# Optimization experiments

Hardware: AMD Instinct MI355X
Metric: run time of the kernel (lower is better)

The kernel has to match this reference:

```python
"""Hybrid decoder layer: parallel head groups (Hymba-style) of a causal multi-scale pooling mixer,
an S5 diagonal state-space mixer and a 4-head cross-attention into memory tokens, all fed by one
combined input projection, each branch SiLU-gated (Mamba-style), concatenated into one output
projection, wrapped in sandwich RMSNorm (Gemma-2 style).

Inputs:  x   (BATCH, SEQ, D_MODEL) float32 residual stream
         mem (BATCH, N_MEM, D_MODEL) float32 memory tokens
         per-layer parameters stacked along a leading DEPTH axis
Output:  (BATCH, SEQ, D_MODEL)
"""
import math
import jax, jax.numpy as jnp
from jax import lax

D_MODEL = 1024
BATCH = 32
SEQ = 2048
DEPTH = 1

MIX_W = D_MODEL
POOL_W = (3 * D_MODEL) // 8
SSM_W = (3 * D_MODEL) // 8
ATT_W = D_MODEL - POOL_W - SSM_W
IN_W = 2 * MIX_W
POOL_WINDOWS = (2, 4, 8, 16)
POOL_GROUPS = len(POOL_WINDOWS)
POOL_GW = POOL_W // POOL_GROUPS
SSM_GROUP = 16
SSM_NG = SSM_W // SSM_GROUP
SSM_N = 64
DT_MIN = 1e-3
DT_MAX = 1e-1
N_MEM = 256
MEM_HEADS = 4
MEM_HD = ATT_W // MEM_HEADS
EPS = 1e-6


def rmsnorm(x, g):
    xf = x.astype(jnp.float32)
    xf = xf * lax.rsqrt(jnp.mean(xf * xf, axis=-1, keepdims=True) + EPS)
    return (xf * g.astype(jnp.float32)).astype(x.dtype)


def pool_mixer(u, w_pool, pool_scale):
    """Causal multi-scale average pooling minus identity, per-group linear map, per-channel scale.
    u: (B, L, POOL_W)"""
    b, l, _ = u.shape
    uf = u.astype(jnp.float32)
    cs0 = jnp.concatenate([jnp.zeros((b, 1, POOL_W), jnp.float32), jnp.cumsum(uf, axis=1)], axis=1)
    pos = jnp.arange(1, l + 1, dtype=jnp.float32)[None, :, None]
    outs = []
    for gi, w in enumerate(POOL_WINDOWS):
        sl = slice(gi * POOL_GW, (gi + 1) * POOL_GW)
        c = cs0[..., sl]
        lower = jnp.concatenate([jnp.zeros((b, w - 1, POOL_GW), jnp.float32), c[:, :l - w + 1]], axis=1)
        mean = (c[:, 1:] - lower) / jnp.minimum(pos, float(w))
        outs.append(jnp.einsum('blc,cd->bld', mean - uf[..., sl], w_pool[gi].astype(jnp.float32)))
    y = jnp.concatenate(outs, axis=-1) * pool_scale.astype(jnp.float32)
    return y.astype(u.dtype)


def _ssm_combine(e1, e2):
    a1, b1 = e1
    a2, b2 = e2
    return a1 * a2, a2 * b1 + b2


def s5_mixer(u, a_re, a_im, log_dt, b_re, b_im, c_re, c_im, d_skip, w_glu):
    """S5 complex-diagonal MIMO SSM per channel group, ZOH discretisation, parallel scan, GLU.
    u: (B, L, SSM_W)"""
    bsz, l, _ = u.shape
    f32 = jnp.float32
    uf = u.astype(f32).reshape(bsz, l, SSM_NG, SSM_GROUP)
    lam = lax.complex(a_re.astype(f32), a_im.astype(f32))
    dt = jnp.exp(log_dt.astype(f32))[:, None]
    lam_bar = jnp.exp(lam * dt)
    b_mat = lax.complex(b_re.astype(f32), b_im.astype(f32))
    c_mat = lax.complex(c_re.astype(f32), c_im.astype(f32))
    b_bar = ((lam_bar - 1.0) / lam)[..., None] * b_mat
    bu = jnp.einsum('blgc,gnc->blgn', uf.astype(jnp.complex64), b_bar)
    lam_all = jnp.broadcast_to(lam_bar, bu.shape)
    _, hs = lax.associative_scan(_ssm_combine, (lam_all, bu), axis=1)
    y = jnp.einsum('blgn,gcn->blgc', hs, c_mat).real + d_skip.astype(f32).reshape(SSM_NG, SSM_GROUP) * uf
    y = jax.nn.gelu(y.reshape(bsz, l, SSM_W))
    z = y @ w_glu.astype(f32)
    out = z[..., :SSM_W] * jax.nn.sigmoid(z[..., SSM_W:])
    return out.astype(u.dtype)


def memory_attention(q, mem, g_mem, w_kv):
    """4-head cross-attention from every position into the fixed memory tokens.
    q: (B, L, ATT_W), mem: (B, N_MEM, D_MODEL)"""
    bsz, l, _ = q.shape
    m = rmsnorm(mem, g_mem)
    kv = m @ w_kv
    k = kv[..., :ATT_W].reshape(bsz, -1, MEM_HEADS, MEM_HD).astype(jnp.float32)
    v = kv[..., ATT_W:].reshape(bsz, -1, MEM_HEADS, MEM_HD).astype(jnp.float32)
    qh = q.reshape(bsz, l, MEM_HEADS, MEM_HD).astype(jnp.float32)
    s = jnp.einsum('blhd,bmhd->bhlm', qh, k) * (MEM_HD ** -0.5)
    p = jax.nn.softmax(s, axis=-1)
    o = jnp.einsum('bhlm,bmhd->blhd', p, v).reshape(bsz, l, ATT_W)
    return o.astype(q.dtype)


def setup_inputs(seed: int = 0) -> dict:
    key = jax.random.key(seed)
    ks = jax.random.split(key, 20)
    f32 = jnp.float32
    nrm = lambda k, shape, s: jax.random.normal(k, shape, f32) * s
    n_idx = jnp.arange(SSM_N, dtype=f32)
    a_re = -0.5 + nrm(ks[5], (DEPTH, SSM_NG, SSM_N), 1e-2)
    a_im = math.pi * n_idx[None, None, :] + nrm(ks[6], (DEPTH, SSM_NG, SSM_N), 1e-2)
    log_dt = jax.random.uniform(ks[7], (DEPTH, SSM_NG), f32, math.log(DT_MIN), math.log(DT_MAX))
    return {
        "x": nrm(ks[0], (BATCH, SEQ, D_MODEL), 1.0),
        "mem": nrm(ks[1], (BATCH, N_MEM, D_MODEL), 1.0),
        "g_pre": 1.0 + nrm(ks[2], (DEPTH, D_MODEL), 0.02),
        "w_in": nrm(ks[3], (DEPTH, D_MODEL, IN_W), D_MODEL ** -0.5),
        "w_pool": nrm(ks[4], (DEPTH, POOL_GROUPS, POOL_GW, POOL_GW), POOL_GW ** -0.5),
        "pool_scale": 1.0 + nrm(ks[8], (DEPTH, POOL_W), 0.02),
        "a_re": a_re,
        "a_im": a_im,
        "log_dt": log_dt,
        "b_re": nrm(ks[9], (DEPTH, SSM_NG, SSM_N, SSM_GROUP), (2 * SSM_GROUP) ** -0.5),
        "b_im": nrm(ks[10], (DEPTH, SSM_NG, SSM_N, SSM_GROUP), (2 * SSM_GROUP) ** -0.5),
        "c_re": nrm(ks[11], (DEPTH, SSM_NG, SSM_GROUP, SSM_N), (2 * SSM_N) ** -0.5),
        "c_im": nrm(ks[12], (DEPTH, SSM_NG, SSM_GROUP, SSM_N), (2 * SSM_N) ** -0.5),
        "d_skip": nrm(ks[13], (DEPTH, SSM_W), 1.0),
        "w_glu": nrm(ks[14], (DEPTH, SSM_W, 2 * SSM_W), SSM_W ** -0.5),
        "g_mem": 1.0 + nrm(ks[15], (DEPTH, D_MODEL), 0.02),
        "w_kv": nrm(ks[16], (DEPTH, D_MODEL, 2 * ATT_W), D_MODEL ** -0.5),
        "w_out": nrm(ks[17], (DEPTH, MIX_W, D_MODEL), MIX_W ** -0.5),
        "g_post": 1.0 + nrm(ks[18], (DEPTH, D_MODEL), 0.02),
    }


def reference(x, mem, g_pre, w_in, w_pool, pool_scale, a_re, a_im, log_dt, b_re, b_im,
              c_re, c_im, d_skip, w_glu, g_mem, w_kv, w_out, g_post):
    for i in range(DEPTH):
        h = rmsnorm(x, g_pre[i])
        proj = h @ w_in[i]
        val, gate = proj[..., :MIX_W], proj[..., MIX_W:]
        u_pool = val[..., :POOL_W]
        u_ssm = val[..., POOL_W:POOL_W + SSM_W]
        q = val[..., POOL_W + SSM_W:]
        y_pool = pool_mixer(u_pool, w_pool[i], pool_scale[i])
        y_ssm = s5_mixer(u_ssm, a_re[i], a_im[i], log_dt[i], b_re[i], b_im[i],
                         c_re[i], c_im[i], d_skip[i], w_glu[i])
        y_att = memory_attention(q, mem, g_mem[i], w_kv[i])
        y = jnp.concatenate([y_pool, y_ssm, y_att], axis=-1) * jax.nn.silu(gate)
        out = y @ w_out[i]
        x = x + rmsnorm(out, g_post[i])
    return x
```

## Files before the change

### kernel.hip

```cpp
#include <hip/hip_runtime.h>
#include <hip/hip_cooperative_groups.h>
#include <cstdio>
#include <cstdint>
namespace cg = cooperative_groups;

#ifndef ONE_LAUNCH
#define ONE_LAUNCH 1
#endif

#define LAS __attribute__((address_space(3)))
typedef unsigned short bf16_t;
typedef short bf16x8 __attribute__((ext_vector_type(8)));
typedef float f32x4 __attribute__((ext_vector_type(4)));
typedef unsigned u32x4 __attribute__((ext_vector_type(4)));
typedef unsigned u32x2 __attribute__((ext_vector_type(2)));

constexpr int NB = 32, SEQ = 2048, DM = 1024, NTOK = NB * SEQ;
constexpr int POOLW = 384, SSMW = 384, ATTW = 256, INW = 2048;
constexpr int NG = 24, SN = 64, SG = 16;
constexpr int CT = 32, NCH = SEQ / CT, NRC = NB * NCH;
constexpr int UK = CT * SG;
constexpr int UROW = NG * 640 + 64;
constexpr int NMEM = 256, NH = 4, HD = 64;
constexpr float EPS = 1e-6f;
// ... 210 lines not shown
                    const int row = u.pm * BM + ai * HALF + wr * 64 + m * 16 + fr, b = row >> 8, mm = row & 255;
                    const f32x4 v0 = acc[ai][bj][m][0], v1 = acc[ai][bj][m][1];
                    if (u.pn == 0) *(u32x4*)(KB + ((size_t)(b * NH + hh) * NMEM + mm) * HD + d0) = pack8(v0, v1);
                    else { bf16_t* p = VT + ((size_t)(b * NH + hh) * HD + d0) * NMEM + mm;
#pragma unroll
                        for (int j = 0; j < 4; ++j) { p[j * NMEM] = f2bf(v0[j]); p[(4 + j) * NMEM] = f2bf(v1[j]); } }
                }
        }
    }
};
struct EpiS2 {
    static constexpr bool PERM = true;
    bf16_t* YB;
    __device__ __forceinline__ void operator()(const Acc& acc, const Unit& u, int wr, int wc, int fr, int fq) const {
#pragma unroll
        for (int bj = 0; bj < 2; ++bj) {
            const int j0 = u.pn * BM + 128 * bj + 32 * wc + 8 * fq, t = j0 >> 4, cp = j0 & 15;
#pragma unroll
            for (int ai = 0; ai < 2; ++ai)
#pragma unroll
                for (int m = 0; m < 4; ++m) {
                    const int row = u.pm * BM + ai * HALF + wr * 64 + m * 16 + fr;
                    f32x4 v0 = acc[ai][bj][m][0], v1 = acc[ai][bj][m][1];
#pragma unroll
                    for (int j = 0; j < 4; ++j) { v0[j] = gelu_tanh_f(v0[j]); v1[j] = gelu_tanh_f(v1[j]); }
                    *(u32x4*)(YB + ((size_t)row * CT + t) * SSMW + u.aux * SG + cp) = pack8(v0, v1);
                }
        }
    }
};
struct EpiGlu {
    static constexpr bool PERM = true;
    const bf16_t* PROJ; bf16_t* GB;
    __device__ __forceinline__ void operator()(const Acc& acc, const Unit& u, int wr, int wc, int fr, int fq) const {
        const int jj0 = (u.pn * BM + 32 * wc + 8 * fq) >> 1;
        const unsigned row0 = (unsigned)(u.pm * BM + wr * 64 + fr);
        const unsigned goff0 = (row0 * INW + 1024 + 384 + jj0) * 2u, ooff0 = (row0 * DM + 384 + jj0) * 2u;
#pragma unroll
        for (int ai = 0; ai < 2; ++ai)
#pragma unroll
            for (int m = 0; m < 4; ++m) {
                const unsigned goff = goff0 + (unsigned)(ai * HALF + m * 16) * INW * 2u, ooff = ooff0 + (unsigned)(ai * HALF + m * 16) * DM * 2u;
#pragma unroll
                for (int bj = 0; bj < 2; ++bj) {
                    const f32x4 z1 = acc[ai][bj][m][0], z2 = acc[ai][bj][m][1];
                    const u32x2 sg = *(const u32x2*)((const char*)PROJ + (goff + 128u * bj));
                    const float o0 = z1[0] * sigmoid_f(z2[0]) * bf_lo(sg.x), o1 = z1[1] * sigmoid_f(z2[1]) * bf_hi(sg.x);
                    const float o2 = z1[2] * sigmoid_f(z2[2]) * bf_lo(sg.y), o3 = z1[3] * sigmoid_f(z2[3]) * bf_hi(sg.y);
                    u32x2 w; w.x = cvt_pk_bf16(o0, o1); w.y = cvt_pk_bf16(o2, o3);
                    *(u32x2*)((char*)GB + (ooff + 128u * bj)) = w;
                }
                asm volatile("" ::: "memory");
            }
    }
};
struct EpiOut {
    static constexpr bool PERM = true;
    bf16_t* OB; float* SSQ;
    __device__ __forceinline__ void operator()(const Acc& acc, const Unit& u, int wr, int wc, int fr, int fq) const {
#pragma unroll
        for (int ai = 0; ai < 2; ++ai)
#pragma unroll
            for (int m = 0; m < 4; ++m) {
                const int row = u.pm * BM + ai * HALF + wr * 64 + m * 16 + fr;
                float s = 0.f;
#pragma unroll
                for (int bj = 0; bj < 2; ++bj) {
                    const int col0 = u.pn * BM + 128 * bj + 32 * wc + 8 * fq;
                    const f32x4 v0 = acc[ai][bj][m][0], v1 = acc[ai][bj][m][1];
                    s += (v0[0] * v0[0] + v0[1] * v0[1]) + (v0[2] * v0[2] + v0[3] * v0[3]) + (v1[0] * v1[0] + v1[1] * v1[1]) + (v1[2] * v1[2] + v1[3] * v1[3]);
                    *(u32x4*)(OB + (size_t)row * DM + col0) = pack8(v0, v1);
                }
                s += __shfl_xor(s, 16); s += __shfl_xor(s, 32);
                if (fq == 0) SSQ[(size_t)row * 16 + u.pn * 4 + wc] = s;
            }
    }
};
}


#define XB_TMO      128
#define XB_XCNT(j)  (256  + 64 * (j))
#define XB_XSUB(j)  (1280 + 64 * (j))
#define XB_XGEN(j)  (2304 + 64 * (j))
#define XB_TOP      3328
#define XB_TOPGEN   3392
#define XCD_BAR_WORDS 3456
#define XB_SPIN_CAP (1u << 18)
__device__ __forceinline__ unsigned xb_ld(unsigned* p)              { return __hip_atomic_load(p, __ATOMIC_RELAXED, __HIP_MEMORY_SCOPE_AGENT); }
__device__ __forceinline__ unsigned xb_add(unsigned* p, unsigned v) { return __hip_atomic_fetch_add(p, v, __ATOMIC_RELAXED, __HIP_MEMORY_SCOPE_AGENT); }
__device__ __forceinline__ unsigned xb_xcc_id() { return (unsigned)__builtin_amdgcn_s_getreg((3 << 11) | 20) & 0xFu; }
#define XB_SPIN(cond, bar) do { unsigned _sp = 0; while (cond) { __builtin_amdgcn_s_sleep(1); \
    if ((++_sp & 255u) == 0u) { if (xb_ld(&(bar)[XB_TMO])) break; if (_sp > XB_SPIN_CAP) { atomicAdd(&(bar)[XB_TMO], 1u); break; } } } } while (0)
struct XcdBarrier { unsigned* bar; unsigned x; volatile LAS unsigned* st; };
__device__ __forceinline__ XcdBarrier xcd_barrier_post(unsigned* bar, volatile LAS unsigned* st) {
    XcdBarrier b; b.bar = bar; b.x = xb_xcc_id(); b.st = st;
    if (threadIdx.x == 0) (void)xb_add(&bar[XB_XCNT(b.x)], 1u);
    return b;
}
__device__ __forceinline__ void xcd_barrier_complete(unsigned* bar, unsigned x, unsigned& nloc, unsigned& nx) {
    const unsigned G = gridDim.x * gridDim.y * gridDim.z;
    unsigned sum, cnt, mine, sp = 0u;
    for (;;) {
        sum = 0u; cnt = 0u; mine = 0u;
#pragma unroll
        for (unsigned j = 0; j < 16; ++j) { const unsigned c = xb_ld(&bar[XB_XCNT(j)]); sum += c; cnt += (c > 0u) ? 1u : 0u; mine = (j == x) ? c : mine; }
        if (sum == G) break;
        __builtin_amdgcn_s_sleep(1);
        if ((++sp & 255u) == 0u) { if (xb_ld(&bar[XB_TMO])) break; if (sp > XB_SPIN_CAP) { atomicAdd(&bar[XB_TMO], 1u); break; } }
    }
    nloc = mine > 0u ? mine : 1u; nx = cnt > 0u ? cnt : 1u;
}
__device__ __forceinline__ void xcd_barrier(const XcdBarrier& b) {
    asm volatile("s_waitcnt vmcnt(0)" ::: "memory");
    __syncthreads();
    if (threadIdx.x == 0) {
        unsigned* bar = b.bar;
        __builtin_amdgcn_s_waitcnt(0);
        unsigned nloc = b.st[0], nx = b.st[1];
        if (nloc == 0u) { xcd_barrier_complete(bar, b.x, nloc, nx); b.st[0] = nloc; b.st[1] = nx; }
        const unsigned old = xb_add(&bar[XB_XSUB(b.x)], 1u);
        const unsigned gen = old / nloc;
        if (old + 1u == (gen + 1u) * nloc) {
            __builtin_amdgcn_fence(__ATOMIC_RELEASE, "agent");
            asm volatile("s_waitcnt vmcnt(0)" ::: "memory");
            const unsigned og = xb_add(&bar[XB_TOP], 1u);
            const unsigned tg = og / nx;
            if (og + 1u == (tg + 1u) * nx) xb_add(&bar[XB_TOPGEN], 1u);
            else XB_SPIN(xb_ld(&bar[XB_TOPGEN]) == tg, bar);
            __builtin_amdgcn_fence(__ATOMIC_ACQUIRE, "agent");
            xb_add(&bar[XB_XGEN(b.x)], 1u);
            asm volatile("s_waitcnt vmcnt(0)" ::: "memory");
        } else {
            XB_SPIN(xb_ld(&bar[XB_XGEN(b.x)]) == gen, bar);
            __builtin_amdgcn_fence(__ATOMIC_ACQUIRE, "agent");
            asm volatile("s_waitcnt vmcnt(0)" ::: "memory");
        }
    }
    __syncthreads();
}

struct Args {
    const float* x; const float* mem; const float* g_pre; const float* w_in; const float* w_pool; const float* pool_scale;
    const float* a_re; const float* a_im; const float* log_dt; const float* b_re; const float* b_im; const float* c_re; const float* c_im;
    const float* d_skip; const float* w_glu; const float* g_mem; const float* w_kv; const float* w_out; const float* g_post;
    float* out; unsigned char* ws; int ph_lo, ph_hi;
};

__device__ __forceinline__ float wave_sum(float v) {
    v += __shfl_xor(v, 32); v += __shfl_xor(v, 16); v += __shfl_xor(v, 8); v += __shfl_xor(v, 4); v += __shfl_xor(v, 2); v += __shfl_xor(v, 1); return v;
}

__device__ __forceinline__ void rmsnorm_rows(const float* src, const float* g, bf16_t* dst, int nrows, int gwave, int nwaves, int lane) {
    for (int row = gwave; row < nrows; row += nwaves) {
        const f32x4* p = (const f32x4*)(src + (size_t)row * DM);
        f32x4 v[4]; float ss = 0.f;
#pragma unroll
        for (int i = 0; i < 4; ++i) { v[i] = p[lane + 64 * i]; ss += (v[i][0] * v[i][0] + v[i][1] * v[i][1]) + (v[i][2] * v[i][2] + v[i][3] * v[i][3]); }
        ss = wave_sum(ss);
        const float rs = rsqrtf(ss * (1.0f / DM) + EPS);
#pragma unroll
        for (int i = 0; i < 4; ++i) { const f32x4 gv = ((const f32x4*)g)[lane + 64 * i];
            u32x2 w; w.x = cvt_pk_bf16(v[i][0] * rs * gv[0], v[i][1] * rs * gv[1]); w.y = cvt_pk_bf16(v[i][2] * rs * gv[2], v[i][3] * rs * gv[3]);
            *(u32x2*)(dst + (size_t)row * DM + 4 * (lane + 64 * i)) = w; }
    }
}

template <int MODE>
__device__ __forceinline__ void tr_tile(const float* src, int ld_src, int k0, int n0, bf16_t* dst, int ld_dst, LAS float* tile, int tid) {
    __syncthreads();
    for (int e = tid; e < 4096; e += 512) { const int kk = e >> 6, nn = e & 63; tile[kk * 65 + nn] = src[(size_t)(k0 + kk) * ld_src + n0 + nn]; }
    __syncthreads();
    for (int e = tid; e < 4096; e += 512) { const int nn = e >> 6, kk = e & 63; int n = n0 + nn;
        if (MODE == 1) { n = (n < 384) ? (8 * (n >> 2) + (n & 3)) : (8 * ((n - 384) >> 2) + 4 + ((n - 384) & 3)); }
        dst[(size_t)n * ld_dst + k0 + kk] = f2bf(tile[kk * 65 + nn]); }
}

__global__ void __launch_bounds__(512, 2) mega(Args a) {
    extern __shared__ __attribute__((aligned(16))) unsigned char lds_raw[];
    LAS unsigned char* lds = (LAS unsigned char*)lds_raw;
    const int G = gridDim.x, bid = blockIdx.x;
#define TIDS int tid = threadIdx.x; asm volatile("" : "+v"(tid)); const int lane = tid & 63, wave = tid >> 6; (void)lane; (void)wave
#define WSP unsigned char* ws = a.ws; asm volatile("" : "+s"(ws))
#define HB ((bf16_t*)(ws + WS_HB))
#define GBUF ((bf16_t*)(ws + WS_HB))
#define PROJ ((bf16_t*)(ws + WS_PROJ))
#define OBUF ((bf16_t*)(ws + WS_PROJ))
#define UBUF ((bf16_t*)(ws + WS_UBUF))
#define SEND ((float*)(ws + WS_SEND))
#define YBUF ((bf16_t*)(ws + WS_YBUF))
#define SSQ ((float*)(ws + WS_SSQ))
#define MBF ((bf16_t*)(ws + WS_MB))
#define KB ((bf16_t*)(ws + WS_KB))
#define VT ((bf16_t*)(ws + WS_VT))
#define WIN ((bf16_t*)(ws + WS_WIN))
#define WKV ((bf16_t*)(ws + WS_WKV))
#define WGLU ((bf16_t*)(ws + WS_WGLU))
#define WOUT ((bf16_t*)(ws + WS_WOUT))
#define BS1 ((bf16_t*)(ws + WS_BS1))
#define BS2 ((bf16_t*)(ws + WS_BS2))
#define LAMT ((float*)(ws + WS_LAMT))
    const int lo = a.ph_lo, hi = a.ph_hi;
    if (threadIdx.x < 4) ((LAS unsigned*)(lds + 131072))[threadIdx.x] = 0u;
    __syncthreads();
    XcdBarrier gbar; gbar.bar = (unsigned*)(a.ws + WS_CTL); gbar.x = 0; gbar.st = (volatile LAS unsigned*)(lds + 131072);
    if (hi - lo > 1) gbar = xcd_barrier_post((unsigned*)(a.ws + WS_CTL), (volatile LAS unsigned*)(lds + 131072));
    if (hi > 8) cg::this_grid().sync();
#ifndef PH_MASK
#define PH_MASK 0xff
#endif
#ifndef PROBE_MASK
#define PROBE_MASK 0
#endif
#define IN(k) (((PH_MASK >> (k)) & 1) && lo <= (k) && (k) < hi)
#define REPS(k) for (int rep_ = 0; rep_ < (((PROBE_MASK >> (k)) & 1) ? 2 : 1); ++rep_)
#define SEAM(k) do { if (IN(k) && IN((k) + 1)) { xcd_barrier(gbar); } } while (0)

    if (IN(0)) REPS(0) {
        WSP;
        TIDS;
        LAS float* sm = (LAS float*)lds;
        constexpr int N_SSM = NG * CT, N_TRIN = 26 * 16, N_TROUT = 256, N_TRGLU = 72, N_TRKV = 128, N_FOLD = 64;
        constexpr int I1 = N_SSM, I2 = I1 + N_TRIN, I3 = I2 + N_TROUT, I4 = I3 + N_TRGLU, I5 = I4 + N_TRKV, I6 = I5 + N_FOLD;
        for (int item = bid; item < I6; item += G) {
            if (item < I1) {
                const int g = item / CT, j = item % CT;
                __syncthreads();
                if (tid < 64) {
                    const int n = tid; const float ar = a.a_re[g * SN + n], ai = a.a_im[g * SN + n], dt = expf(a.log_dt[g]);
                    const float xr = ar * dt, yi = ai * dt;
                    float s0, c0, s1, c1, sy, cy;
                    const float m0 = expf((float)j * xr); sincosf((float)j * yi, &s0, &c0);
                    const float m1 = expf((float)(j + 1) * xr); sincosf((float)(j + 1) * yi, &s1, &c1);
                    const float e1 = expm1f(xr); sincosf(yi, &sy, &cy); const float sh = sinf(0.5f * yi);
                    const float br = e1 * cy - 2.f * sh * sh, bi = (e1 + 1.f) * sy;
                    const float den = 1.f / (ar * ar + ai * ai);
                    const float cr = (br * ar + bi * ai) * den, ci = (bi * ar - br * ai) * den;
                    const float ljr = m0 * c0, lji = m0 * s0;
                    sm[n] = ljr; sm[64 + n] = lji; sm[128 + n] = m1 * c1; sm[192 + n] = m1 * s1;
                    sm[256 + n] = ljr * cr - lji * ci; sm[320 + n] = ljr * ci + lji * cr;
                    if (j == CT - 1) { LAMT[(g * SN + n) * 2] = m1 * c1; LAMT[(g * SN + n) * 2 + 1] = m1 * s1; }
                }
                __syncthreads();
                bf16_t* bs2 = BS2 + (size_t)g * 512 * 640;
                if (tid < 256) {
                    const int cp = tid >> 4, c = tid & 15; float kv = 0.f;
                    for (int n = 0; n < SN; ++n) {
                        const float Br = a.b_re[((size_t)g * SN + n) * SG + c], Bi = a.b_im[((size_t)g * SN + n) * SG + c];
                        const float Cr = a.c_re[((size_t)g * SG + cp) * SN + n], Ci = a.c_im[((size_t)g * SG + cp) * SN + n];
                        const float lr = sm[256 + n], li = sm[320 + n];
                        const float pr = lr * Br - li * Bi, pi = lr * Bi + li * Br;
                        kv += Cr * pr - Ci * pi;
                    }
                    if (j == 0 && c == cp) kv += a.d_skip[g * SG + cp];
                    const bf16_t kb = f2bf(kv);
                    for (int t = j; t < CT; ++t) { const int s = t - j;
                        bs2[(size_t)(t * SG + cp) * 640 + s * SG + c] = kb;
                        if (j > 0) bs2[(size_t)(s * SG + cp) * 640 + t * SG + c] = 0; }
                } else {
#pragma unroll
                    for (int r = 0; r < 4; ++r) { const int idx = (tid - 256) + 256 * r, cp = idx >> 6, n = idx & 63;
                        const float Cr = a.c_re[((size_t)g * SG + cp) * SN + n], Ci = a.c_im[((size_t)g * SG + cp) * SN + n];
                        const float lr = sm[128 + n], li = sm[192 + n];
                        bs2[(size_t)(j * SG + cp) * 640 + 512 + n] = f2bf(Cr * lr - Ci * li);
                        bs2[(size_t)(j * SG + cp) * 640 + 576 + n] = f2bf(-(Cr * li + Ci * lr)); }
                }
                {
                    const int s = CT - 1 - j, p = g >> 1, gl = g & 1;
                    bf16_t* bs1 = BS1 + (size_t)p * 256 * 1280;
#pragma unroll
                    for (int r = 0; r < 2; ++r) { const int idx = tid + 512 * r, n = idx >> 4, c = idx & 15;
                        const float Br = a.b_re[((size_t)g * SN + n) * SG + c], Bi = a.b_im[((size_t)g * SN + n) * SG + c];
                        const float lr = sm[256 + n], li = sm[320 + n];
                        bs1[(size_t)(gl * 128 + n) * 1280 + gl * 640 + s * SG + c] = f2bf(lr * Br - li * Bi);
                        bs1[(size_t)(gl * 128 + 64 + n) * 1280 + gl * 640 + s * SG + c] = f2bf(lr * Bi + li * Br); }
                    for (int idx = tid; idx < 128 * 24; idx += 512) { const int rr = idx / 24, q = idx % 24; int col;
                        if (q < 16) col = (1 - gl) * 640 + s * SG + q; else if (q < 20) col = gl * 640 + 512 + 4 * s + (q - 16); else col = (1 - gl) * 640 + 512 + 4 * s + (q - 20);
                        bs1[(size_t)(gl * 128 + rr) * 1280 + col] = 0; }
                }
            } else if (item < I2) { const int it = item - I1, ntl = it / 16, kt = it % 16; tr_tile<0>(a.w_in, INW, 64 * kt, 384 + 64 * ntl, WIN, DM, sm, tid); }
            else if (item < I3) { const int it = item - I2, ntl = it / 16, kt = it % 16; tr_tile<0>(a.w_out, DM, 64 * kt, 64 * ntl, WOUT, DM, sm, tid); }
            else if (item < I4) { const int it = item - I3, ntl = it / 6, kt = it % 6; tr_tile<1>(a.w_glu, 768, 64 * kt, 64 * ntl, WGLU, 384, sm, tid); }
            else if (item < I5) { const int it = item - I4, ntl = it / 16, kt = it % 16; tr_tile<0>(a.w_kv, 512, 64 * kt, 64 * ntl, WKV, DM, sm, tid); }
            else {
                const int it = item - I5, kt = it >> 2, gi = it & 3, k0 = 64 * kt;
                LAS float* At = sm; LAS float* Wp = sm + 64 * 97;
                __syncthreads();
                for (int e = tid; e < 64 * 96; e += 512) { const int kk = e / 96, c = e % 96; At[kk * 97 + c] = a.w_in[(size_t)(k0 + kk) * INW + gi * 96 + c]; }
                for (int e = tid; e < 96 * 96; e += 512) Wp[e] = a.w_pool[(size_t)gi * 9216 + e];
                __syncthreads();
                const int kk = tid & 63, d0 = (tid >> 6) * 12;
                float ac[12];
#pragma unroll
                for (int i = 0; i < 12; ++i) ac[i] = 0.f;
                for (int c = 0; c < 96; ++c) { const float av = At[kk * 97 + c];
#pragma unroll
                    for (int i = 0; i < 12; ++i) ac[i] += av * Wp[c * 96 + d0 + i]; }
#pragma unroll
                for (int i = 0; i < 12; ++i) { const int d = gi * 96 + d0 + i; WIN[(size_t)d * DM + k0 + kk] = f2bf(ac[i] * a.pool_scale[d]); }
            }
        }
        for (int idx = bid * 512 + tid; idx < NRC * NG * 16; idx += G * 512) { const int row = idx / (NG * 16), rem = idx % (NG * 16), g = rem >> 4, q = rem & 15;
            *(u32x4*)(UBUF + (size_t)row * UROW + g * 640 + 512 + q * 8) = (u32x4){0u, 0u, 0u, 0u}; }
        rmsnorm_rows(a.mem, a.g_mem, MBF, NB * NMEM, bid * 8 + wave, G * 8, lane);
        rmsnorm_rows(a.x, a.g_pre, HB, NTOK, bid * 8 + wave, G * 8, lane);
    }
    SEAM(0);

    if (IN(1)) REPS(1) {
        WSP;
        pg8::Gemm g{HB, WIN, DM, DM, DM}; pg8::OrderStd S; S.init(NTOK, INW, DM, DM, G, bid);
        pg8::EpiIn E{PROJ, UBUF};
        pg8::gemm_phase<pg8::EpiIn, pg8::OrderStd>(lds, g, S, E);
    }
    SEAM(1);

    if (IN(2)) REPS(2) {
        WSP;
        { pg8::Gemm g{UBUF, BS1, UROW, 1280, 1280}; pg8::OrderS1 S{G, bid}; pg8::EpiS1 E{SEND};
          pg8::gemm_phase<pg8::EpiS1, pg8::OrderS1>(lds, g, S, E); }
        { pg8::Gemm g{MBF, WKV, DM, DM, DM}; pg8::OrderStd S; S.init(NB * NMEM, 512, DM, DM, G, (bid + 160) % G); pg8::EpiKV E{KB, VT};
          pg8::gemm_phase<pg8::EpiKV, pg8::OrderStd>(lds, g, S, E); }
    }
    SEAM(2);

    if (IN(3)) REPS(3) {
        WSP;
        TIDS;
        for (int idx = bid * 512 + tid; idx < NB * NG * SN; idx += G * 512) {
            const int b = idx / (NG * SN), rem = idx % (NG * SN), g = rem >> 6, n = rem & 63;
            const float lr = LAMT[(g * SN + n) * 2], li = LAMT[(g * SN + n) * 2 + 1];
            float hr = 0.f, hi2 = 0.f;
            for (int k = 0; k < NCH; ++k) {
                const size_t row = (size_t)b * NCH + k;
                UBUF[row * UROW + g * 640 + 512 + n] = f2bf(hr); UBUF[row * UROW + g * 640 + 576 + n] = f2bf(hi2);
                const float sr = SEND[row * 3072 + g * 128 + n], si = SEND[row * 3072 + g * 128 + 64 + n];
                const float nr = lr * hr - li * hi2 + sr, ni = lr * hi2 + li * hr + si; hr = nr; hi2 = ni;
            }
        }
    }
    SEAM(3);

    if (IN(4)) REPS(4) {
        WSP;
        { pg8::Gemm g{UBUF, BS2, UROW, 640, 640}; pg8::OrderS2 S{G, bid}; pg8::EpiS2 E{YBUF};
          pg8::gemm_phase<pg8::EpiS2, pg8::OrderS2>(lds, g, S, E); }
        TIDS;
        for (int it = bid * 512 + tid; it < (NTOK / 16) * 48; it += G * 512) {
            const int run = it / 48, cgp = it % 48, b = run >> 7, t0 = (run & 127) * 16, gi = cgp / 12, w = 2 << gi;
            const bf16_t* zb = PROJ + (size_t)b * SEQ * INW + 8 * cgp;
            float S[8];
#pragma unroll
            for (int k = 0; k < 8; ++k) S[k] = 0.f;
            for (int i = 1; i < w; ++i) { const int tt = t0 - i; if (tt >= 0) { const u32x4 v = *(const u32x4*)(zb + (size_t)tt * INW);
                S[0] += bf_lo(v.x); S[1] += bf_hi(v.x); S[2] += bf_lo(v.y); S[3] += bf_hi(v.y); S[4] += bf_lo(v.z); S[5] += bf_hi(v.z); S[6] += bf_lo(v.w); S[7] += bf_hi(v.w); } }
            for (int dt = 0; dt < 16; ++dt) {
                const int t = t0 + dt; const u32x4 v = *(const u32x4*)(zb + (size_t)t * INW);
                float z[8] = {bf_lo(v.x), bf_hi(v.x), bf_lo(v.y), bf_hi(v.y), bf_lo(v.z), bf_hi(v.z), bf_lo(v.w), bf_hi(v.w)};
                const float inv = 1.0f / (float)((t + 1) < w ? (t + 1) : w);
                const u32x4 gv = *(const u32x4*)(PROJ + ((size_t)b * SEQ + t) * INW + 1024 + 8 * cgp);
                const float sg[8] = {bf_lo(gv.x), bf_hi(gv.x), bf_lo(gv.y), bf_hi(gv.y), bf_lo(gv.z), bf_hi(gv.z), bf_lo(gv.w), bf_hi(gv.w)};
                float o[8];
#pragma unroll
                for (int k = 0; k < 8; ++k) { S[k] += z[k]; o[k] = (S[k] * inv - z[k]) * sg[k]; }
                u32x4 wv; wv.x = cvt_pk_bf16(o[0], o[1]); wv.y = cvt_pk_bf16(o[2], o[3]); wv.z = cvt_pk_bf16(o[4], o[5]); wv.w = cvt_pk_bf16(o[6], o[7]);
                *(u32x4*)(GBUF + ((size_t)b * SEQ + t) * DM + 8 * cgp) = wv;
                const int tr = t - w + 1;
                if (tr >= 0) { const u32x4 r = *(const u32x4*)(zb + (size_t)tr * INW);
                    S[0] -= bf_lo(r.x); S[1] -= bf_hi(r.x); S[2] -= bf_lo(r.y); S[3] -= bf_hi(r.y); S[4] -= bf_lo(r.z); S[5] -= bf_hi(r.z); S[6] -= bf_lo(r.w); S[7] -= bf_hi(r.w); }
            }
        }
    }
    SEAM(4);

    if (IN(5)) REPS(5) {
        WSP;
#ifndef NO_GLU
        { pg8::Gemm g{YBUF, WGLU, SSMW, SSMW, SSMW}; pg8::OrderStd S; S.init(NTOK, 768, SSMW, SSMW, G, bid); pg8::EpiGlu E{PROJ, GBUF};
          pg8::gemm_phase<pg8::EpiGlu, pg8::OrderStd>(lds, g, S, E); }
#endif
#ifndef NO_ATT
        TIDS;
        constexpr int VOFF = 256 * 144;
        const int fr = lane & 15, fq = lane >> 4;
        for (int item = bid; item < NB * 16 * NH; item += G) {
            const int b = item >> 6, rem = item & 63, h = rem & 3, tile = rem >> 2;
            const bf16_t* Kg = KB + (size_t)(b * NH + h) * NMEM * HD; const bf16_t* Vg = VT + (size_t)(b * NH + h) * HD * NMEM;
            __syncthreads();
            for (int e = tid; e < 2048; e += 512) { const int m = e >> 3, dc = e & 7; const u32x4 v = *(const u32x4*)(Kg + m * HD + dc * 8);
                const int slot = (m & ~31) + 16 * ((m >> 2) & 1) + 4 * ((m >> 3) & 3) + (m & 3);
                *(LAS u32x4*)(lds + slot * 144 + dc * 16) = v; }
            for (int e = tid; e < 2048; e += 512) { const int d = e >> 5, mc = e & 31; const u32x4 v = *(const u32x4*)(Vg + d * NMEM + mc * 8);
                *(LAS u32x4*)(lds + VOFF + d * 528 + mc * 16) = v; }
            __syncthreads();
            const size_t token = (size_t)b * SEQ + tile * 128 + wave * 16 + fr;
            bf16x8 qf[2];
#pragma unroll
            for (int kk = 0; kk < 2; ++kk) qf[kk] = *(const bf16x8*)(PROJ + token * INW + 768 + h * HD + 32 * kk + 8 * fq);
            f32x4 s[8][2];
            float mx = -3.0e38f;
#pragma unroll
            for (int blk = 0; blk < 8; ++blk)
#pragma unroll
                for (int sub = 0; sub < 2; ++sub) {
                    f32x4 ac = (f32x4){0.f, 0.f, 0.f, 0.f};
#pragma unroll
                    for (int kk = 0; kk < 2; ++kk) { const bf16x8 af = *(const LAS bf16x8*)(lds + (32 * blk + 16 * sub + fr) * 144 + (32 * kk + 8 * fq) * 2);
                        ac = __builtin_amdgcn_mfma_f32_16x16x32_bf16(af, qf[kk], ac, 0, 0, 0); }
                    s[blk][sub] = ac;
                    mx = fmaxf(mx, fmaxf(fmaxf(ac[0], ac[1]), fmaxf(ac[2], ac[3])));
                }
            mx = fmaxf(mx, __shfl_xor(mx, 16)); mx = fmaxf(mx, __shfl_xor(mx, 32));
            float sum = 0.f; bf16x8 pb[8];
#pragma unroll
            for (int blk = 0; blk < 8; ++blk) {
                f32x4 p0, p1;
#pragma unroll
                for (int j = 0; j < 4; ++j) { p0[j] = __builtin_amdgcn_exp2f(s[blk][0][j] - mx); p1[j] = __builtin_amdgcn_exp2f(s[blk][1][j] - mx); }
                sum += (p0[0] + p0[1]) + (p0[2] + p0[3]) + (p1[0] + p1[1]) + (p1[2] + p1[3]);
                const u32x4 pw = pg8::pack8(p0, p1); pb[blk] = __builtin_bit_cast(bf16x8, pw);
            }
            sum += __shfl_xor(sum, 16); sum += __shfl_xor(sum, 32);
            const float inv = 1.0f / sum;
#pragma unroll
            for (int dt = 0; dt < 4; ++dt) {
                f32x4 o = (f32x4){0.f, 0.f, 0.f, 0.f};
#pragma unroll
                for (int blk = 0; blk < 8; ++blk) { const bf16x8 vf = *(const LAS bf16x8*)(lds + VOFF + (16 * dt + fr) * 528 + (32 * blk + 8 * fq) * 2);
                    o = __builtin_amdgcn_mfma_f32_16x16x32_bf16(vf, pb[blk], o, 0, 0, 0); }
                const int d0 = 16 * dt + 4 * fq;
                const u32x2 sg = *(const u32x2*)(PROJ + token * INW + 1024 + 768 + h * HD + d0);
                u32x2 wv; wv.x = cvt_pk_bf16(o[0] * inv * bf_lo(sg.x), o[1] * inv * bf_hi(sg.x)); wv.y = cvt_pk_bf16(o[2] * inv * bf_lo(sg.y), o[3] * inv * bf_hi(sg.y));
                *(u32x2*)(GBUF + token * DM + 768 + h * HD + d0) = wv;
            }
        }
#endif
    }
    SEAM(5);

    if (IN(6)) REPS(6) {
        WSP;
        pg8::Gemm g{GBUF, WOUT, DM, DM, DM}; pg8::OrderStd S; S.init(NTOK, DM, DM, DM, G, bid); pg8::EpiOut E{OBUF, SSQ};
        pg8::gemm_phase<pg8::EpiOut, pg8::OrderStd>(lds, g, S, E);
    }
    SEAM(6);
#ifdef PROBE_SYNCS
    for (int q_ = 0; q_ < PROBE_SYNCS; ++q_) xcd_barrier(gbar);
#endif

    if (IN(7)) REPS(7) {
        WSP;
        TIDS;
        for (int row = bid * 8 + wave; row < NTOK; row += G * 8) {
            float ss = (lane < 16) ? SSQ[(size_t)row * 16 + lane] : 0.f;
            ss = wave_sum(ss);
            const float rs = rsqrtf(ss * (1.0f / DM) + EPS);
#pragma unroll
            for (int i = 0; i < 4; ++i) { const int c = 4 * (lane + 64 * i);
                const u32x2 ov = *(const u32x2*)(OBUF + (size_t)row * DM + c);
                const f32x4 xv = *(const f32x4*)(a.x + (size_t)row * DM + c); const f32x4 gv = *(const f32x4*)(a.g_post + c);
                f32x4 r; r[0] = xv[0] + bf_lo(ov.x) * rs * gv[0]; r[1] = xv[1] + bf_hi(ov.x) * rs * gv[1]; r[2] = xv[2] + bf_lo(ov.y) * rs * gv[2]; r[3] = xv[3] + bf_hi(ov.y) * rs * gv[3];
                *(f32x4*)(a.out + (size_t)row * DM + c) = r; }
        }
    }
#undef IN
#undef SEAM
}

extern "C" void kernel_launch(void* const* d_in, const int* in_sizes, int n_in, void* d_out, int out_size, void* d_ws, size_t ws_size, hipStream_t stream) {
    static int grid = 0;
    if (grid == 0) {
        if (n_in != 19 || ws_size < WS_END) { fprintf(stderr, "kernel_launch: unexpected inputs (n_in %d, ws %zu < %zu)\n", n_in, ws_size, (size_t)WS_END); grid = -1; return; }
        int dev = 0, cus = 0, per_cu = 0;
        hipGetDevice(&dev); hipDeviceGetAttribute(&cus, hipDeviceAttributeMultiprocessorCount, dev);
        if (hipFuncSetAttribute((const void*)mega, hipFuncAttributeMaxDynamicSharedMemorySize, LDS_BYTES) != hipSuccess) { fprintf(stderr, "kernel_launch: hipFuncSetAttribute failed\n"); grid = -1; return; }
        if (hipOccupancyMaxActiveBlocksPerMultiprocessor(&per_cu, (const void*)mega, 512, LDS_BYTES) != hipSuccess || per_cu < 1) { fprintf(stderr, "kernel_launch: occupancy query says %d\n", per_cu); per_cu = 1; }
        (void)hipGetLastError();
        grid = cus;
    }
    if (grid < 0) return;
    Args a{};
    a.x = (const float*)d_in[0]; a.mem = (const float*)d_in[1]; a.g_pre = (const float*)d_in[2]; a.w_in = (const float*)d_in[3]; a.w_pool = (const float*)d_in[4];
    a.pool_scale = (const float*)d_in[5]; a.a_re = (const float*)d_in[6]; a.a_im = (const float*)d_in[7]; a.log_dt = (const float*)d_in[8]; a.b_re = (const float*)d_in[9];
    a.b_im = (const float*)d_in[10]; a.c_re = (const float*)d_in[11]; a.c_im = (const float*)d_in[12]; a.d_skip = (const float*)d_in[13]; a.w_glu = (const float*)d_in[14];
    a.g_mem = (const float*)d_in[15]; a.w_kv = (const float*)d_in[16]; a.w_out = (const float*)d_in[17]; a.g_post = (const float*)d_in[18];
    a.out = (float*)d_out; a.ws = (unsigned char*)d_ws;
    (void)hipMemsetAsync((char*)d_ws + WS_CTL, 0, CTL_BYTES, stream);
#if ONE_LAUNCH
    a.ph_lo = 0; a.ph_hi = 8;
    void* args[] = {&a};
    hipError_t e = hipLaunchCooperativeKernel((const void*)mega, dim3(grid), dim3(512), args, LDS_BYTES, stream);
    if (e != hipSuccess) fprintf(stderr, "kernel_launch: cooperative launch failed: %s (grid %d)\n", hipGetErrorString(e), grid);
#else
    for (int p = 0; p < 8; ++p) { a.ph_lo = p; a.ph_hi = p + 1; hipLaunchKernelGGL(mega, dim3(grid), dim3(512), LDS_BYTES, stream, a); }
#endif
}
```

Measured before the change: 1.026 ms.

## Stage SSM B/C params in LDS, dynamic pool work queue, reuse attention K/V

Several independent changes. The SSM setup now stages B and C parameters in LDS instead of re-reading them from global memory in inner loops. The pooling pass becomes a dynamically scheduled work queue driven by a global atomic counter. Each memory-attention item now processes four 128-token passes per K/V load to amortise LDS staging, and rmsnorm handles two rows per wave for more memory-level parallelism. The atomic queue adds per-item barriers, relies on a counter being zeroed in a control area, and gives fewer attention items for load balancing.

```diff
diff --git a/kernel.hip b/kernel.hip
--- a/kernel.hip
+++ b/kernel.hip
@@ -386,17 +386,22 @@
 }
 
 __device__ __forceinline__ void rmsnorm_rows(const float* src, const float* g, bf16_t* dst, int nrows, int gwave, int nwaves, int lane) {
-    for (int row = gwave; row < nrows; row += nwaves) {
-        const f32x4* p = (const f32x4*)(src + (size_t)row * DM);
-        f32x4 v[4]; float ss = 0.f;
-#pragma unroll
-        for (int i = 0; i < 4; ++i) { v[i] = p[lane + 64 * i]; ss += (v[i][0] * v[i][0] + v[i][1] * v[i][1]) + (v[i][2] * v[i][2] + v[i][3] * v[i][3]); }
-        ss = wave_sum(ss);
-        const float rs = rsqrtf(ss * (1.0f / DM) + EPS);
+    for (int row = 2 * gwave; row < nrows; row += 2 * nwaves) {
+        const f32x4* p0 = (const f32x4*)(src + (size_t)row * DM); const f32x4* p1 = p0 + DM / 4;
+        f32x4 v0[4], v1[4]; float ss0 = 0.f, ss1 = 0.f;
+#pragma unroll
+        for (int i = 0; i < 4; ++i) { v0[i] = p0[lane + 64 * i]; v1[i] = p1[lane + 64 * i]; }
+#pragma unroll
+        for (int i = 0; i < 4; ++i) { ss0 += (v0[i][0] * v0[i][0] + v0[i][1] * v0[i][1]) + (v0[i][2] * v0[i][2] + v0[i][3] * v0[i][3]);
+                                      ss1 += (v1[i][0] * v1[i][0] + v1[i][1] * v1[i][1]) + (v1[i][2] * v1[i][2] + v1[i][3] * v1[i][3]); }
+        ss0 = wave_sum(ss0); ss1 = wave_sum(ss1);
+        const float rs0 = rsqrtf(ss0 * (1.0f / DM) + EPS), rs1 = rsqrtf(ss1 * (1.0f / DM) + EPS);
 #pragma unroll
         for (int i = 0; i < 4; ++i) { const f32x4 gv = ((const f32x4*)g)[lane + 64 * i];
-            u32x2 w; w.x = cvt_pk_bf16(v[i][0] * rs * gv[0], v[i][1] * rs * gv[1]); w.y = cvt_pk_bf16(v[i][2] * rs * gv[2], v[i][3] * rs * gv[3]);
-            *(u32x2*)(dst + (size_t)row * DM + 4 * (lane + 64 * i)) = w; }
+            u32x2 w; w.x = cvt_pk_bf16(v0[i][0] * rs0 * gv[0], v0[i][1] * rs0 * gv[1]); w.y = cvt_pk_bf16(v0[i][2] * rs0 * gv[2], v0[i][3] * rs0 * gv[3]);
+            *(u32x2*)(dst + (size_t)row * DM + 4 * (lane + 64 * i)) = w;
+            w.x = cvt_pk_bf16(v1[i][0] * rs1 * gv[0], v1[i][1] * rs1 * gv[1]); w.y = cvt_pk_bf16(v1[i][2] * rs1 * gv[2], v1[i][3] * rs1 * gv[3]);
+            *(u32x2*)(dst + (size_t)(row + 1) * DM + 4 * (lane + 64 * i)) = w; }
     }
 }
 
@@ -409,6 +414,35 @@
         if (MODE == 1) { n = (n < 384) ? (8 * (n >> 2) + (n & 3)) : (8 * ((n - 384) >> 2) + 4 + ((n - 384) & 3)); }
         dst[(size_t)n * ld_dst + k0 + kk] = f2bf(tile[kk * 65 + nn]); }
 }
+
+__device__ __forceinline__ void pool_item(unsigned char* ws, int id, int tid) {
+    bf16_t* const PROJ = (bf16_t*)(ws + WS_PROJ); bf16_t* const GBUF = (bf16_t*)(ws + WS_HB);
+    { const int it = id * 512 + tid;
+            const int run = it / 48, cgp = it % 48, b = run >> 7, t0 = (run & 127) * 16, gi = cgp / 12, w = 2 << gi;
+            const bf16_t* zb = PROJ + (size_t)b * SEQ * INW + 8 * cgp;
+            float S[8];
+#pragma unroll
+            for (int k = 0; k < 8; ++k) S[k] = 0.f;
+            for (int i = 1; i < w; ++i) { const int tt = t0 - i; if (tt >= 0) { const u32x4 v = *(const u32x4*)(zb + (size_t)tt * INW);
+                S[0] += bf_lo(v.x); S[1] += bf_hi(v.x); S[2] += bf_lo(v.y); S[3] += bf_hi(v.y); S[4] += bf_lo(v.z); S[5] += bf_hi(v.z); S[6] += bf_lo(v.w); S[7] += bf_hi(v.w); } }
+            for (int dt = 0; dt < 16; ++dt) {
+                const int t = t0 + dt; const u32x4 v = *(const u32x4*)(zb + (size_t)t * INW);
+                float z[8] = {bf_lo(v.x), bf_hi(v.x), bf_lo(v.y), bf_hi(v.y), bf_lo(v.z), bf_hi(v.z), bf_lo(v.w), bf_hi(v.w)};
+                const float inv = 1.0f / (float)((t + 1) < w ? (t + 1) : w);
+                const u32x4 gv = *(const u32x4*)(PROJ + ((size_t)b * SEQ + t) * INW + 1024 + 8 * cgp);
+                const float sg[8] = {bf_lo(gv.x), bf_hi(gv.x), bf_lo(gv.y), bf_hi(gv.y), bf_lo(gv.z), bf_hi(gv.z), bf_lo(gv.w), bf_hi(gv.w)};
+                float o[8];
+#pragma unroll
+                for (int k = 0; k < 8; ++k) { S[k] += z[k]; o[k] = (S[k] * inv - z[k]) * sg[k]; }
+                u32x4 wv; wv.x = cvt_pk_bf16(o[0], o[1]); wv.y = cvt_pk_bf16(o[2], o[3]); wv.z = cvt_pk_bf16(o[4], o[5]); wv.w = cvt_pk_bf16(o[6], o[7]);
+                *(u32x4*)(GBUF + ((size_t)b * SEQ + t) * DM + 8 * cgp) = wv;
+                const int tr = t - w + 1;
+                if (tr >= 0) { const u32x4 r = *(const u32x4*)(zb + (size_t)tr * INW);
+                    S[0] -= bf_lo(r.x); S[1] -= bf_hi(r.x); S[2] -= bf_lo(r.y); S[3] -= bf_hi(r.y); S[4] -= bf_lo(r.z); S[5] -= bf_hi(r.z); S[6] -= bf_lo(r.w); S[7] -= bf_hi(r.w); }
+            }
+        }
+}
+#define QW(k) ((unsigned*)(a.ws + WS_CTL) + 3520 + 64 * (k))
 
 __global__ void __launch_bounds__(512, 2) mega(Args a) {
     extern __shared__ __attribute__((aligned(16))) unsigned char lds_raw[];
@@ -459,7 +493,12 @@
         for (int item = bid; item < I6; item += G) {
             if (item < I1) {
                 const int g = item / CT, j = item % CT;
+                LAS float* sBr = sm + 512; LAS float* sBi = sm + 1536; LAS float* sCr = sm + 2560; LAS float* sCi = sm + 3616;
                 __syncthreads();
+#pragma unroll
+                for (int r = 0; r < 2; ++r) { const int idx = tid + 512 * r;
+                    sBr[idx] = a.b_re[(size_t)g * 1024 + idx]; sBi[idx] = a.b_im[(size_t)g * 1024 + idx];
+                    sCr[(idx >> 6) * 65 + (idx & 63)] = a.c_re[(size_t)g * 1024 + idx]; sCi[(idx >> 6) * 65 + (idx & 63)] = a.c_im[(size_t)g * 1024 + idx]; }
                 if (tid < 64) {
                     const int n = tid; const float ar = a.a_re[g * SN + n], ai = a.a_im[g * SN + n], dt = expf(a.log_dt[g]);
                     const float xr = ar * dt, yi = ai * dt;
@@ -480,8 +519,8 @@
                 if (tid < 256) {
                     const int cp = tid >> 4, c = tid & 15; float kv = 0.f;
                     for (int n = 0; n < SN; ++n) {
-                        const float Br = a.b_re[((size_t)g * SN + n) * SG + c], Bi = a.b_im[((size_t)g * SN + n) * SG + c];
-                        const float Cr = a.c_re[((size_t)g * SG + cp) * SN + n], Ci = a.c_im[((size_t)g * SG + cp) * SN + n];
+                        const float Br = sBr[n * SG + c], Bi = sBi[n * SG + c];
+                        const float Cr = sCr[cp * 65 + n], Ci = sCi[cp * 65 + n];
                         const float lr = sm[256 + n], li = sm[320 + n];
                         const float pr = lr * Br - li * Bi, pi = lr * Bi + li * Br;
                         kv += Cr * pr - Ci * pi;
@@ -494,7 +533,7 @@
                 } else {
 #pragma unroll
                     for (int r = 0; r < 4; ++r) { const int idx = (tid - 256) + 256 * r, cp = idx >> 6, n = idx & 63;
-                        const float Cr = a.c_re[((size_t)g * SG + cp) * SN + n], Ci = a.c_im[((size_t)g * SG + cp) * SN + n];
+                        const float Cr = sCr[cp * 65 + n], Ci = sCi[cp * 65 + n];
                         const float lr = sm[128 + n], li = sm[192 + n];
                         bs2[(size_t)(j * SG + cp) * 640 + 512 + n] = f2bf(Cr * lr - Ci * li);
                         bs2[(size_t)(j * SG + cp) * 640 + 576 + n] = f2bf(-(Cr * li + Ci * lr)); }
@@ -504,7 +543,7 @@
                     bf16_t* bs1 = BS1 + (size_t)p * 256 * 1280;
 #pragma unroll
                     for (int r = 0; r < 2; ++r) { const int idx = tid + 512 * r, n = idx >> 4, c = idx & 15;
-                        const float Br = a.b_re[((size_t)g * SN + n) * SG + c], Bi = a.b_im[((size_t)g * SN + n) * SG + c];
+                        const float Br = sBr[n * SG + c], Bi = sBi[n * SG + c];
                         const float lr = sm[256 + n], li = sm[320 + n];
                         bs1[(size_t)(gl * 128 + n) * 1280 + gl * 640 + s * SG + c] = f2bf(lr * Br - li * Bi);
                         bs1[(size_t)(gl * 128 + 64 + n) * 1280 + gl * 640 + s * SG + c] = f2bf(lr * Bi + li * Br); }
@@ -580,30 +619,15 @@
         { pg8::Gemm g{UBUF, BS2, UROW, 640, 640}; pg8::OrderS2 S{G, bid}; pg8::EpiS2 E{YBUF};
           pg8::gemm_phase<pg8::EpiS2, pg8::OrderS2>(lds, g, S, E); }
         TIDS;
-        for (int it = bid * 512 + tid; it < (NTOK / 16) * 48; it += G * 512) {
-            const int run = it / 48, cgp = it % 48, b = run >> 7, t0 = (run & 127) * 16, gi = cgp / 12, w = 2 << gi;
-            const bf16_t* zb = PROJ + (size_t)b * SEQ * INW + 8 * cgp;
-            float S[8];
-#pragma unroll
-            for (int k = 0; k < 8; ++k) S[k] = 0.f;
-            for (int i = 1; i < w; ++i) { const int tt = t0 - i; if (tt >= 0) { const u32x4 v = *(const u32x4*)(zb + (size_t)tt * INW);
-                S[0] += bf_lo(v.x); S[1] += bf_hi(v.x); S[2] += bf_lo(v.y); S[3] += bf_hi(v.y); S[4] += bf_lo(v.z); S[5] += bf_hi(v.z); S[6] += bf_lo(v.w); S[7] += bf_hi(v.w); } }
-            for (int dt = 0; dt < 16; ++dt) {
-                const int t = t0 + dt; const u32x4 v = *(const u32x4*)(zb + (size_t)t * INW);
-                float z[8] = {bf_lo(v.x), bf_hi(v.x), bf_lo(v.y), bf_hi(v.y), bf_lo(v.z), bf_hi(v.z), bf_lo(v.w), bf_hi(v.w)};
-                const float inv = 1.0f / (float)((t + 1) < w ? (t + 1) : w);
-                const u32x4 gv = *(const u32x4*)(PROJ + ((size_t)b * SEQ + t) * INW + 1024 + 8 * cgp);
-                const float sg[8] = {bf_lo(gv.x), bf_hi(gv.x), bf_lo(gv.y), bf_hi(gv.y), bf_lo(gv.z), bf_hi(gv.z), bf_lo(gv.w), bf_hi(gv.w)};
-                float o[8];
-#pragma unroll
-                for (int k = 0; k < 8; ++k) { S[k] += z[k]; o[k] = (S[k] * inv - z[k]) * sg[k]; }
-                u32x4 wv; wv.x = cvt_pk_bf16(o[0], o[1]); wv.y = cvt_pk_bf16(o[2], o[3]); wv.z = cvt_pk_bf16(o[4], o[5]); wv.w = cvt_pk_bf16(o[6], o[7]);
-                *(u32x4*)(GBUF + ((size_t)b * SEQ + t) * DM + 8 * cgp) = wv;
-                const int tr = t - w + 1;
-                if (tr >= 0) { const u32x4 r = *(const u32x4*)(zb + (size_t)tr * INW);
-                    S[0] -= bf_lo(r.x); S[1] -= bf_hi(r.x); S[2] -= bf_lo(r.y); S[3] -= bf_hi(r.y); S[4] -= bf_lo(r.z); S[5] -= bf_hi(r.z); S[6] -= bf_lo(r.w); S[7] -= bf_hi(r.w); }
-            }
-        }
+        { volatile LAS int* slot = (volatile LAS int*)(lds + 131072 + 16);
+          for (;;) {
+              __syncthreads();
+              if (tid == 0) { const unsigned v = __hip_atomic_fetch_add(QW(0), 1u, __ATOMIC_RELAXED, __HIP_MEMORY_SCOPE_AGENT); *slot = (v < 384u) ? (int)v : -1; }
+              __syncthreads();
+              const int id = *slot;
+              if (id < 0) break;
+              pool_item(a.ws, id, tid);
+          } }
     }
     SEAM(4);
 
@@ -617,8 +641,8 @@
         TIDS;
         constexpr int VOFF = 256 * 144;
         const int fr = lane & 15, fq = lane >> 4;
-        for (int item = bid; item < NB * 16 * NH; item += G) {
-            const int b = item >> 6, rem = item & 63, h = rem & 3, tile = rem >> 2;
+        for (int item = bid; item < NB * 4 * NH; item += G) {
+            const int b = item >> 4, rem = item & 15, h = rem & 3, qt = rem >> 2;
             const bf16_t* Kg = KB + (size_t)(b * NH + h) * NMEM * HD; const bf16_t* Vg = VT + (size_t)(b * NH + h) * HD * NMEM;
             __syncthreads();
             for (int e = tid; e < 2048; e += 512) { const int m = e >> 3, dc = e & 7; const u32x4 v = *(const u32x4*)(Kg + m * HD + dc * 8);
@@ -627,7 +651,8 @@
             for (int e = tid; e < 2048; e += 512) { const int d = e >> 5, mc = e & 31; const u32x4 v = *(const u32x4*)(Vg + d * NMEM + mc * 8);
                 *(LAS u32x4*)(lds + VOFF + d * 528 + mc * 16) = v; }
             __syncthreads();
-            const size_t token = (size_t)b * SEQ + tile * 128 + wave * 16 + fr;
+            for (int pass = 0; pass < 4; ++pass) {
+            const size_t token = (size_t)b * SEQ + qt * 512 + pass * 128 + wave * 16 + fr;
             bf16x8 qf[2];
 #pragma unroll
             for (int kk = 0; kk < 2; ++kk) qf[kk] = *(const bf16x8*)(PROJ + token * INW + 768 + h * HD + 32 * kk + 8 * fq);
@@ -666,6 +691,7 @@
                 const u32x2 sg = *(const u32x2*)(PROJ + token * INW + 1024 + 768 + h * HD + d0);
                 u32x2 wv; wv.x = cvt_pk_bf16(o[0] * inv * bf_lo(sg.x), o[1] * inv * bf_hi(sg.x)); wv.y = cvt_pk_bf16(o[2] * inv * bf_lo(sg.y), o[3] * inv * bf_hi(sg.y));
                 *(u32x2*)(GBUF + token * DM + 768 + h * HD + d0) = wv;
+            }
             }
         }
 #endif
```

Result: faster. 976.6 us (-4.8%).
